# Performance work log

Hardware: AMD Instinct MI355X
Metric: run time of the kernel (lower is better)

Reference implementation:

```python
"""One inference step (1 layer) of a hybrid decoder with parallel head groups.

Each layer has a macaron pair of half-step SwiGLU FFNs around one token-mixing
sub-layer. The mixing sub-layer applies ONE combined input projection. Its columns
are split among the head groups of two causal mixers:
  A: sliding-window (128) grouped-query attention with per-head sinks and a
     shared T5 relative-position bias, computed in banded 128-query blocks.
  B: gated short convolution y = B * conv3(C * h) over 16 groups of 128 channels.
The two groups' outputs are concatenated and passed through ONE output projection.
Every sub-layer is pre-RMSNorm with adaLN shift / scale / gate from a
per-sequence conditioning vector c. One final RMSNorm is applied at the end.

Inputs:
  x_prompt (BATCH, SEQ, D_MODEL)        positions 0..SEQ-1
  x_sample (DEC_BATCH, DEC_SEQ, D_MODEL) positions PAST_LEN..PAST_LEN+DEC_SEQ-1
  c_prompt (BATCH, D_MODEL), c_sample (DEC_BATCH, D_MODEL)
  cache_k, cache_v (DEPTH, DEC_BATCH, WB, N_KV_HEADS, HEAD_DIM)
      window buffers, WB = min(WINDOW, PAST_LEN)
  state_conv (DEPTH, DEC_BATCH, CONV_WIDTH-1, CONV_DIM)
      last conv-input rows
Outputs (tuple):
  y_prompt (BATCH, SEQ, D_MODEL)
  y_sample (DEC_BATCH, DEC_SEQ, D_MODEL)
  k_win_prompt, v_win_prompt (DEPTH, BATCH, min(WINDOW, SEQ), N_KV_HEADS, HEAD_DIM)
  conv_prompt (DEPTH, BATCH, CONV_WIDTH-1, CONV_DIM)
  k_win_sample, v_win_sample (DEPTH, DEC_BATCH, WB, N_KV_HEADS, HEAD_DIM)
  conv_sample (DEPTH, DEC_BATCH, CONV_WIDTH-1, CONV_DIM)
"""
import math, functools
import jax, jax.numpy as jnp
from jax import lax

D_MODEL = 4096
BATCH = 1
SEQ = 8192
DEPTH = 1
DEC_BATCH = 128
DEC_SEQ = 8
PAST_LEN = 8192

HEAD_DIM = 128
ATTN_DIM = D_MODEL // 2
N_HEADS = ATTN_DIM // HEAD_DIM
N_KV_HEADS = 4
GQA_GROUP = N_HEADS // N_KV_HEADS
KV_DIM = N_KV_HEADS * HEAD_DIM
CONV_DIM = D_MODEL - ATTN_DIM
CONV_WIDTH = 3
WINDOW = 128
BLOCK = 128
N_BUCKETS = 32
MAX_DISTANCE = 128
D_FF = 11008
N_MOD = 9
PROJ_DIM = ATTN_DIM + 2 * KV_DIM + 3 * CONV_DIM
EPS = 1e-6
NEG = -1e30


def _rmsnorm(x, g):
    xf = x.astype(jnp.float32)
    y = xf * lax.rsqrt(jnp.mean(xf * xf, axis=-1, keepdims=True) + EPS)
    return (y * g.astype(jnp.float32)).astype(x.dtype)


def _modulate(h, shift, scale):
    return h * (1 + scale) + shift


def _swiglu(h, w1, w3, w2):
    return (jax.nn.silu(h @ w1) * (h @ w3)) @ w2


def _t5_bucket(dist):
    n = jnp.maximum(dist, 0)
    max_exact = N_BUCKETS // 2
    nf = jnp.maximum(n, 1).astype(jnp.float32)
    large = max_exact + (jnp.log(nf / max_exact) / math.log(MAX_DISTANCE / max_exact)
                         * (N_BUCKETS - max_exact)).astype(jnp.int32)
    large = jnp.minimum(large, N_BUCKETS - 1)
    return jnp.where(n < max_exact, n, large)


def _rel_bias(dist, table):
    b = jnp.moveaxis(table[_t5_bucket(dist)].astype(jnp.float32), -1, 0)
    return b.reshape(N_KV_HEADS, GQA_GROUP, *dist.shape)


def _sink_attention(q, k, v, bias, valid, sinks):
    s = jnp.einsum('...qhgd,...khd->...hgqk', q, k).astype(jnp.float32) * (HEAD_DIM ** -0.5) + bias
    s = jnp.where(valid, s, NEG)
    sk = sinks.astype(jnp.float32).reshape(N_KV_HEADS, GQA_GROUP, 1, 1)
    m = jnp.maximum(jnp.max(s, axis=-1, keepdims=True), sk)
    p = jnp.exp(s - m)
    denom = jnp.sum(p, axis=-1, keepdims=True) + jnp.exp(sk - m)
    p = (p / denom).astype(v.dtype)
    return jnp.einsum('...hgqk,...khd->...qhgd', p, v)


def _split(proj):
    cuts = [ATTN_DIM, ATTN_DIM + KV_DIM, ATTN_DIM + 2 * KV_DIM,
            ATTN_DIM + 2 * KV_DIM + CONV_DIM, ATTN_DIM + 2 * KV_DIM + 2 * CONV_DIM]
    return jnp.split(proj, cuts, axis=-1)


def _causal_conv(ucat, conv_w, s_len):
    y = ucat[:, 0:s_len] * conv_w[0]
    for j in range(1, CONV_WIDTH):
        y = y + ucat[:, j:j + s_len] * conv_w[j]
    return y


def _prompt_mixer(proj, sinks, conv_w, rel_bias):
    bp, s_len, _ = proj.shape
    q, k, v, gb, gc, hc = _split(proj)
    nb = s_len // BLOCK
    q = q.reshape(bp, nb, BLOCK, N_KV_HEADS, GQA_GROUP, HEAD_DIM)
    k = k.reshape(bp, s_len, N_KV_HEADS, HEAD_DIM)
    v = v.reshape(bp, s_len, N_KV_HEADS, HEAD_DIM)
    pad = ((0, 0), (1, 0), (0, 0), (0, 0), (0, 0))
    kb = k.reshape(bp, nb, BLOCK, N_KV_HEADS, HEAD_DIM)
    vb = v.reshape(bp, nb, BLOCK, N_KV_HEADS, HEAD_DIM)
    kk = jnp.concatenate([jnp.pad(kb, pad)[:, :-1], kb], axis=2)
    vv = jnp.concatenate([jnp.pad(vb, pad)[:, :-1], vb], axis=2)
    r = jnp.arange(BLOCK)
    cidx = jnp.arange(2 * BLOCK)
    dist = BLOCK + r[:, None] - cidx[None, :]
    kpos = (jnp.arange(nb)[:, None] - 1) * BLOCK + cidx[None, :]
    valid = ((dist >= 0) & (dist <= WINDOW))[None] & (kpos >= 0)[:, None, :]
    valid = valid[:, None, None]
    o = _sink_attention(q, kk, vv, _rel_bias(dist, rel_bias), valid, sinks)
    o = o.reshape(bp, s_len, ATTN_DIM)
    u = gc * hc
    upad = jnp.pad(u, ((0, 0), (CONV_WIDTH - 1, 0), (0, 0)))
    yc = gb * _causal_conv(upad, conv_w, s_len)
    wb = min(WINDOW, s_len)
    state = (k[:, s_len - wb:], v[:, s_len - wb:], u[:, s_len - (CONV_WIDTH - 1):])
    return jnp.concatenate([o, yc], axis=-1), state


def _sample_mixer(proj, ck, cv, cconv, sinks, conv_w, rel_bias):
    bd, s_len, _ = proj.shape
    wb = ck.shape[1]
    q, k, v, gb, gc, hc = _split(proj)
    q = q.reshape(bd, s_len, N_KV_HEADS, GQA_GROUP, HEAD_DIM)
    k = k.reshape(bd, s_len, N_KV_HEADS, HEAD_DIM)
    v = v.reshape(bd, s_len, N_KV_HEADS, HEAD_DIM)
    kk = jnp.concatenate([ck.astype(k.dtype), k], axis=1)
    vv = jnp.concatenate([cv.astype(v.dtype), v], axis=1)
    qpos = PAST_LEN + jnp.arange(s_len)
    kpos = jnp.concatenate([PAST_LEN - wb + jnp.arange(wb), qpos])
    dist = qpos[:, None] - kpos[None, :]
    valid = (dist >= 0) & (dist <= WINDOW) & (kpos >= 0)[None, :]
    o = _sink_attention(q, kk, vv, _rel_bias(dist, rel_bias), valid, sinks)
    o = o.reshape(bd, s_len, ATTN_DIM)
    u = gc * hc
    ucat = jnp.concatenate([cconv.astype(u.dtype), u], axis=1)
    yc = gb * _causal_conv(ucat, conv_w, s_len)
    state = (kk[:, -wb:], vv[:, -wb:], ucat[:, -(CONV_WIDTH - 1):])
    return jnp.concatenate([o, yc], axis=-1), state


def _layer(x, c, mix_fn, g1, w1a, w3a, w2a, g_mix, w_in, w_out, g2, w1b, w3b, w2b, w_ada, b_ada):
    mod = (jax.nn.silu(c) @ w_ada + b_ada).reshape(c.shape[0], N_MOD, D_MODEL)[:, :, None, :]
    h = _modulate(_rmsnorm(x, g1), mod[:, 0], mod[:, 1])
    x = x + 0.5 * mod[:, 2] * _swiglu(h, w1a, w3a, w2a)
    h = _modulate(_rmsnorm(x, g_mix), mod[:, 3], mod[:, 4])
    mixed, state = mix_fn(h @ w_in)
    x = x + mod[:, 5] * (mixed @ w_out)
    h = _modulate(_rmsnorm(x, g2), mod[:, 6], mod[:, 7])
    x = x + 0.5 * mod[:, 8] * _swiglu(h, w1b, w3b, w2b)
    return x, state


def setup_inputs(seed: int = 0) -> dict:
    key = jax.random.key(seed)
    ks = jax.random.split(key, 32)
    f32 = jnp.float32
    wb = min(WINDOW, PAST_LEN)
    nrm = lambda k, shape, s: jax.random.normal(k, shape, f32) * s
    gain = lambda k: 1.0 + 0.05 * jax.random.normal(k, (DEPTH, D_MODEL), f32)
    sd, sf = D_MODEL ** -0.5, D_FF ** -0.5
    return {
        "x_prompt": nrm(ks[0], (BATCH, SEQ, D_MODEL), 1.0),
        "x_sample": nrm(ks[1], (DEC_BATCH, DEC_SEQ, D_MODEL), 1.0),
        "c_prompt": nrm(ks[2], (BATCH, D_MODEL), 1.0),
        "c_sample": nrm(ks[3], (DEC_BATCH, D_MODEL), 1.0),
        "cache_k": nrm(ks[4], (DEPTH, DEC_BATCH, wb, N_KV_HEADS, HEAD_DIM), 1.0),
        "cache_v": nrm(ks[5], (DEPTH, DEC_BATCH, wb, N_KV_HEADS, HEAD_DIM), 1.0),
        "state_conv": nrm(ks[6], (DEPTH, DEC_BATCH, CONV_WIDTH - 1, CONV_DIM), 1.0),
        "rel_bias": nrm(ks[7], (N_BUCKETS, N_HEADS), 0.5),
        "g_ffn1": gain(ks[8]),
        "w1_ffn1": nrm(ks[9], (DEPTH, D_MODEL, D_FF), sd),
        "w3_ffn1": nrm(ks[10], (DEPTH, D_MODEL, D_FF), sd),
        "w2_ffn1": nrm(ks[11], (DEPTH, D_FF, D_MODEL), sf),
        "g_mix": gain(ks[12]),
        "w_in": nrm(ks[13], (DEPTH, D_MODEL, PROJ_DIM), sd),
        "sinks": nrm(ks[14], (DEPTH, N_HEADS), 1.0),
        "conv_w": nrm(ks[15], (DEPTH, CONV_WIDTH, CONV_DIM), CONV_WIDTH ** -0.5),
        "w_out": nrm(ks[16], (DEPTH, D_MODEL, D_MODEL), sd),
        "g_ffn2": gain(ks[17]),
        "w1_ffn2": nrm(ks[18], (DEPTH, D_MODEL, D_FF), sd),
        "w3_ffn2": nrm(ks[19], (DEPTH, D_MODEL, D_FF), sd),
        "w2_ffn2": nrm(ks[20], (DEPTH, D_FF, D_MODEL), sf),
        "w_ada": nrm(ks[21], (DEPTH, D_MODEL, N_MOD * D_MODEL), 0.5 * sd),
        "b_ada": nrm(ks[22], (DEPTH, N_MOD * D_MODEL), 0.02),
        "g_final": 1.0 + 0.05 * jax.random.normal(ks[23], (D_MODEL,), f32),
    }


def reference(x_prompt, x_sample, c_prompt, c_sample, cache_k, cache_v, state_conv, rel_bias,
              g_ffn1, w1_ffn1, w3_ffn1, w2_ffn1, g_mix, w_in, sinks, conv_w, w_out,
              g_ffn2, w1_ffn2, w3_ffn2, w2_ffn2, w_ada, b_ada, g_final):
    xp, xs = x_prompt, x_sample
    kp, vp, cp, ksn, vsn, csn = [], [], [], [], [], []
    for l in range(DEPTH):
        w = (g_ffn1[l], w1_ffn1[l], w3_ffn1[l], w2_ffn1[l], g_mix[l], w_in[l], w_out[l],
             g_ffn2[l], w1_ffn2[l], w3_ffn2[l], w2_ffn2[l], w_ada[l], b_ada[l])
        pmix = functools.partial(_prompt_mixer, sinks=sinks[l], conv_w=conv_w[l], rel_bias=rel_bias)
        smix = functools.partial(_sample_mixer, ck=cache_k[l], cv=cache_v[l], cconv=state_conv[l],
                                 sinks=sinks[l], conv_w=conv_w[l], rel_bias=rel_bias)
        xp, sp = _layer(xp, c_prompt, pmix, *w)
        xs, ss = _layer(xs, c_sample, smix, *w)
        kp.append(sp[0]); vp.append(sp[1]); cp.append(sp[2])
        ksn.append(ss[0]); vsn.append(ss[1]); csn.append(ss[2])
    y_prompt = _rmsnorm(xp, g_final)
    y_sample = _rmsnorm(xs, g_final)
    k_win_prompt, v_win_prompt, conv_prompt = jnp.stack(kp), jnp.stack(vp), jnp.stack(cp)
    k_win_sample, v_win_sample, conv_sample = jnp.stack(ksn), jnp.stack(vsn), jnp.stack(csn)
    return (y_prompt, y_sample, k_win_prompt, v_win_prompt, conv_prompt, k_win_sample, v_win_sample, conv_sample)
```

## Files before the change

kernel.hip:

```cpp
#include <hip/hip_runtime.h>
#include <cstdio>
#include <cstdint>
#ifndef PG8_LOADPRIO
#define PG8_LOADPRIO 0
#endif
namespace pg8 {
#define PG8_LAS __attribute__((address_space(3)))
typedef unsigned short bf16_t;
typedef short bf16x8 __attribute__((ext_vector_type(8)));
typedef float f32x4 __attribute__((ext_vector_type(4)));
typedef unsigned u32x4 __attribute__((ext_vector_type(4)));
typedef unsigned u32x2 __attribute__((ext_vector_type(2)));
typedef int i32x4 __attribute__((ext_vector_type(4)));
typedef int i32x8 __attribute__((ext_vector_type(8)));
__device__ __forceinline__ i32x8 cat8(bf16x8 lo, bf16x8 hi) { return __builtin_shufflevector(__builtin_bit_cast(i32x4, lo), __builtin_bit_cast(i32x4, hi), 0, 1, 2, 3, 4, 5, 6, 7); }
__device__ __forceinline__ unsigned cvt4_fp8(float a, float b, float c, float d) {
    a = __builtin_fminf(__builtin_fmaxf(a, -448.f), 448.f); b = __builtin_fminf(__builtin_fmaxf(b, -448.f), 448.f);
    c = __builtin_fminf(__builtin_fmaxf(c, -448.f), 448.f); d = __builtin_fminf(__builtin_fmaxf(d, -448.f), 448.f);
    int w = 0; w = __builtin_amdgcn_cvt_pk_fp8_f32(a, b, w, false); w = __builtin_amdgcn_cvt_pk_fp8_f32(c, d, w, true); return (unsigned)w; }
constexpr int BM = 256, BK = 64, HALF = 128, HTB = HALF * BK * 2  , STAGE_BYTES = 8 * HTB, NXCD = 8, WGM = 8;

__host__ __device__ __forceinline__ int lds_byte(int r, int c) { const int st = (r >> 4) * 2 + (c >> 5), rr = r & 15, cc = c & 31, ob = rr * 64 + cc * 2; return st * 1024 + (ob ^ (((ob >> 9) & 1) << 5)); }
__host__ __device__ __forceinline__ void stage_rc(int b, int& R, int& C) { const int st = b / 1024, sb = b % 1024, swz = sb ^ (((sb >> 9) & 1) << 5); R = (st >> 1) * 16 + swz / 64; C = (st & 1) * 32 + (swz % 64) / 2; }
__host__ __device__ __forceinline__ int perm32(int rho) { const int n = rho >> 4, i = rho & 15; return 8 * (i >> 2) + 4 * n + (i & 3); }
// ... 223 lines not shown
            for (int ai = 0; ai < 2; ++ai)
#pragma unroll
                for (int m = 0; m < 4; ++m) { const int r = u.pm * BM + ai * HALF + wr * 64 + m * 16 + fr;
                    const void* brow = (r < split_rows) ? rowptr(base_p, (size_t)r, ldc) : rowptr(base_s, (size_t)(r - split_rows), ldc);
                    const float* grow = mod + (size_t)((r < split_rows) ? 0 : 1 + ((r - split_rows) >> 3)) * modld + goff;
                    bf16_t* orow = out + (size_t)r * ldc;
#pragma unroll
                    for (int bj = 0; bj < 2; ++bj)
#pragma unroll
                        for (int n = 0; n < 2; ++n) { const int c = col0 + bj * HALF + n * 16;
                            const f32x4 b = ldb(brow, c), g = *(const f32x4*)(grow + c);
                            stq(orow + c, b + (g * gs) * acc[ai][bj][m][n]); }
                    asm volatile("" ::: "memory"); }
        }
    }
};
template <class Epi, class Sched, bool ALIGN_EPI = false, bool SP2 = false, bool FP8 = false, int DIAG = 0>
__device__ __forceinline__ void gemm_phase(PG8_LAS unsigned char* lds, const Gemm g, const Sched& S, const Epi& E) {
    const int tid = threadIdx.x, wid = __builtin_amdgcn_readfirstlane(tid >> 6), lane = tid & 63, wr = wid >> 2, wc = wid & 3, fr = lane & 15, fq = lane >> 4;
    const int K = g.K, nt = K / BK;
    unsigned voffA[2], voffB[2];
#pragma unroll
    for (int i = 0; i < 2; ++i) { int R, C; stage_rc(tid * 16 + i * 8192, R, C); const int Rb = Epi::PERM ? ((R & ~31) + perm32(R & 31)) : R;
        voffA[i] = (unsigned)(R * K + C) * 2u; voffB[i] = (unsigned)(Rb * K + C) * 2u; }
    const size_t kstep = (size_t)(BK * 2);
    const size_t hstep = (size_t)HALF * K * 2;
    const size_t tstep = 2 * hstep;
    const unsigned ldsw = (unsigned)wid * 1024u;
    const int aoff = lds_byte(wr * 64 + fr, fq * 8), boff = lds_byte(wc * 32 + fr, fq * 8);
#define PG8_SA(b, h) (((b) * 2 + (h)) * HTB)
#define PG8_SB(b, h) ((4 + (b) * 2 + (h)) * HTB)
#define PG8_STAGE(bufoff, gbase, voff) do { if constexpr (DIAG >= 1) break; _Pragma("unroll") for (int _i = 0; _i < 2; ++_i) \
        __builtin_amdgcn_global_load_lds((const unsigned*)((const char*)(gbase) + (voff)[_i]), (PG8_LAS unsigned*)(lds + (bufoff) + ldsw + _i * 8192), 16, 0, 0); } while (0)
#define PG8_LDA(dst, b, h) do { if constexpr (DIAG >= 2) break; _Pragma("unroll") for (int m = 0; m < 4; ++m) _Pragma("unroll") for (int k = 0; k < 2; ++k) dst[m][k] = *(const PG8_LAS bf16x8*)(lds + PG8_SA(b, h) + aoff + m * 2048 + k * 1024); } while (0)
#define PG8_LDB(dst, b, h) do { if constexpr (DIAG >= 2) break; _Pragma("unroll") for (int n = 0; n < 2; ++n) _Pragma("unroll") for (int k = 0; k < 2; ++k) dst[n][k] = *(const PG8_LAS bf16x8*)(lds + PG8_SB(b, h) + boff + n * 2048 + k * 1024); } while (0)
#define PG8_MMA(ai, bj, At, Bt) do { __builtin_amdgcn_s_setprio(1); _Pragma("unroll") for (int m = 0; m < 4; ++m) _Pragma("unroll") for (int n = 0; n < 2; ++n) { \
        if constexpr (FP8) { asm volatile("v_mfma_f32_16x16x128_f8f6f4 %0, %1, %2, %0" : "+v"(acc[ai][bj][m][n]) : "v"(cat8(Bt[n][0], Bt[n][1])), "v"(cat8(At[m][0], At[m][1]))); } \
        else { _Pragma("unroll") for (int k = 0; k < 2; ++k) acc[ai][bj][m][n] = __builtin_amdgcn_mfma_f32_16x16x32_bf16(Bt[n][k], At[m][k], acc[ai][bj][m][n], 0, 0, 0); } } __builtin_amdgcn_s_setprio(0); } while (0)
#define PG8_WAIT_V(n) asm volatile("s_waitcnt vmcnt(" #n ")" ::: "memory")
#define PG8_WAIT_L(n) asm volatile("s_waitcnt lgkmcnt(" #n ")" ::: "memory")
#define PG8_BAR __builtin_amdgcn_s_barrier()
#if PG8_LOADPRIO
#define PG8_LP_ON __builtin_amdgcn_s_setprio(PG8_LOADPRIO)
#define PG8_LP_OFF __builtin_amdgcn_s_setprio(0)
#else
#define PG8_LP_ON do {} while (0)
#define PG8_LP_OFF do {} while (0)
#endif
#define PG8_SCHED __builtin_amdgcn_sched_barrier(0)
    Unit cur, nxt; int ui = 0;
    if (!S.next(0, cur)) return;
    f32x4 acc[2][2][4][2];
#pragma unroll
    for (int a = 0; a < 2; ++a)
#pragma unroll
        for (int b = 0; b < 2; ++b)
#pragma unroll
            for (int m = 0; m < 4; ++m)
#pragma unroll
                for (int n = 0; n < 2; ++n) acc[a][b][m][n] = (f32x4){0.f, 0.f, 0.f, 0.f};
    bf16x8 At[4][2], B0[2][2], B1[2][2];
    if constexpr (DIAG >= 2) { _Pragma("unroll") for (int i = 0; i < 4; ++i) _Pragma("unroll") for (int k = 0; k < 2; ++k) At[i][k] = (bf16x8){0,0,0,0,0,0,0,0}; _Pragma("unroll") for (int i = 0; i < 2; ++i) _Pragma("unroll") for (int k = 0; k < 2; ++k) { B0[i][k] = (bf16x8){0,0,0,0,0,0,0,0}; B1[i][k] = (bf16x8){0,0,0,0,0,0,0,0}; } }
    const char* cA = (const char*)g.A + (size_t)cur.pm * tstep; const char* cB = (const char*)g.Bt + (size_t)cur.pn * tstep;
    int kb = 0, ke = nt; if constexpr (Sched::SK) { kb = cur.kb; ke = cur.ke; }
    const char* pA = cA + (size_t)kb * kstep; const char* pB = cB + (size_t)kb * kstep;
    S.a_ready(cur);
    if constexpr (SP2) {
        PG8_STAGE(PG8_SB(0, 0), pB, voffB); PG8_STAGE(PG8_SB(0, 1), pB + hstep, voffB); PG8_STAGE(PG8_SA(0, 0), pA, voffA); PG8_STAGE(PG8_SA(0, 1), pA + hstep, voffA);
        if (wr == 1) PG8_BAR;
        PG8_WAIT_V(2); PG8_BAR;
        PG8_STAGE(PG8_SB(1, 0), pB + kstep, voffB); PG8_STAGE(PG8_SA(1, 0), pA + kstep, voffA); PG8_STAGE(PG8_SB(1, 1), pB + hstep + kstep, voffB);
        PG8_WAIT_V(6); PG8_BAR;
    } else {
        PG8_STAGE(PG8_SB(0, 0), pB, voffB); PG8_STAGE(PG8_SA(0, 0), pA, voffA); PG8_STAGE(PG8_SB(0, 1), pB + hstep, voffB); PG8_STAGE(PG8_SA(0, 1), pA + hstep, voffA);
        if (wr == 1) PG8_BAR;
        PG8_WAIT_V(4); PG8_BAR;
        PG8_STAGE(PG8_SB(1, 0), pB + kstep, voffB); PG8_STAGE(PG8_SA(1, 0), pA + kstep, voffA); PG8_STAGE(PG8_SB(1, 1), pB + hstep + kstep, voffB);
        PG8_WAIT_V(6); PG8_BAR;
    }
    for (;;) {
        const bool has_next = S.next(ui + 1, nxt);
        const char* nA0 = has_next ? (const char*)g.A + (size_t)nxt.pm * tstep : cA; const char* nB0 = has_next ? (const char*)g.Bt + (size_t)nxt.pn * tstep : cB;
        int nkb = 0; if constexpr (Sched::SK) { if (has_next) nkb = nxt.kb; }
        const char* nA = nA0 + (size_t)nkb * kstep; const char* nB = nB0 + (size_t)nkb * kstep;
        for (int t = kb; t < ke; t += 2) {
            const bool last = (t == ke - 2);
            const char* a1 = cA + (size_t)(t + 1) * kstep;
            const char* a2 = last ? nA : cA + (size_t)(t + 2) * kstep; const char* b2 = last ? nB : cB + (size_t)(t + 2) * kstep;
            const char* a3 = a2 + kstep; const char* b3 = b2 + kstep;
            if (last && has_next) S.a_ready(nxt);
            if constexpr (SP2) {
            PG8_LP_ON; PG8_LDB(B0, 0, 0); PG8_LDB(B1, 0, 1); PG8_SCHED; PG8_LDA(At, 0, 0); PG8_STAGE(PG8_SA(1, 1), a1 + hstep, voffA);
            PG8_LP_OFF; PG8_WAIT_V(8); PG8_WAIT_L(0); PG8_BAR; PG8_MMA(0, 0, At, B0); PG8_MMA(0, 1, At, B1); PG8_BAR; PG8_SCHED;
            PG8_LP_ON; PG8_LDA(At, 0, 1); PG8_STAGE(PG8_SB(0, 0), b2, voffB); PG8_STAGE(PG8_SB(0, 1), b2 + hstep, voffB); PG8_STAGE(PG8_SA(0, 0), a2, voffA);
            PG8_LP_OFF; PG8_WAIT_V(8); PG8_WAIT_L(0); PG8_BAR; PG8_MMA(1, 0, At, B0); PG8_MMA(1, 1, At, B1); PG8_BAR; PG8_SCHED;
// ... 78 lines not shown
constexpr int NWAVES = 8;
constexpr int D = 4096, SEQ = 8192, DBATCH = 128, DSEQ = 8, MS = DBATCH * DSEQ, M = SEQ + MS;
constexpr int FF = 11008, NPROJ = 9216, NMOD = 9, MODW = NMOD * D, MODROWS = 256;
constexpr int C_K = 2048, C_V = 2560, C_GB = 3072, C_GC = 5120, C_HC = 7168;
constexpr int WIN = 128, NHEAD = 16;
constexpr float EPS = 1e-6f;
constexpr float S_H = 8.f, S_W13 = 512.f, S_T = 8.f, S_W2 = 512.f;
constexpr size_t O_YP = 0, O_YS = 33554432, O_KWP = 37748736, O_VWP = 37814272, O_CP = 37879808, O_KWS = 37883904, O_VWS = 46272512, O_CS = 54661120, O_END = 55185408;
enum { I_XP = 0, I_XS, I_CP, I_CS, I_CK, I_CV, I_SC, I_RB, I_G1, I_W1A, I_W3A, I_W2A, I_GM, I_WIN, I_SINK, I_CW, I_WOUT, I_G2, I_W1B, I_W3B, I_W2B, I_WADA, I_BADA, I_GF, N_IN };

constexpr size_t MiB = 1u << 20;
constexpr size_t al(size_t x) { return (x + MiB - 1) / MiB * MiB; }
constexpr size_t WS_CTL = 0, CTL_ZERO_BYTES = 1 * MiB;
constexpr size_t WS_W13A = 1 * MiB;
constexpr size_t WS_W2A  = WS_W13A + al((size_t)2 * FF * D * 2);
constexpr size_t WS_WIN  = WS_W2A + al((size_t)D * FF * 2);
constexpr size_t WS_WOUT = WS_WIN + al((size_t)NPROJ * D * 2);
constexpr size_t WS_W13B = WS_WOUT + al((size_t)D * D * 2);
constexpr size_t WS_W2B  = WS_W13B + al((size_t)2 * FF * D * 2);
constexpr size_t WS_WADA = WS_W2B + al((size_t)D * FF * 2);
constexpr size_t WS_CSI  = WS_WADA + al((size_t)MODW * D * 2);
constexpr size_t WS_MOD  = WS_CSI + al((size_t)MODROWS * D * 2);
constexpr size_t WS_X1   = WS_MOD + al((size_t)MODROWS * MODW * 4);
constexpr size_t WS_H    = WS_X1 + al((size_t)M * D * 4);
constexpr size_t WS_T    = WS_H + al((size_t)M * D * 2);
constexpr size_t WS_PROJ = WS_T + al((size_t)M * FF * 2);
constexpr size_t WS_MIX  = WS_PROJ + al((size_t)M * NPROJ * 2);
constexpr size_t WS_PART = WS_MIX + al((size_t)M * D * 2);
constexpr size_t WS_SKS  = WS_PART + al((size_t)4 * (DBATCH + 1) * 12288 * 4);
constexpr size_t WS_SKS2 = WS_SKS + (size_t)256 * 262144;
constexpr size_t WS_END  = WS_SKS2 + (size_t)256 * 262144;
constexpr int CW_TMO = 0, CW_CODE = 1, CW_BAR = 4096;
constexpr int CW_SK = 16384, CW_SK_STRIDE = 16384;
static_assert((size_t)(CW_SK + 8 * CW_SK_STRIDE) * 4 <= CTL_ZERO_BYTES, "stream-K counters inside the zeroed control region");

constexpr int RING_OFF = 0, RING_BYTES = 131072;
constexpr int SKLIST_OFF = 131072;
constexpr int LDSCTL_OFF = 143360, MISC_OFF = LDSCTL_OFF + 320;
constexpr int LDS_BYTES = 147456;
static_assert(MISC_OFF + 128 <= LDS_BYTES, "LDS map");

#define GAS __attribute__((address_space(1)))
#define LAS __attribute__((address_space(3)))
typedef unsigned short bf16;
typedef unsigned v4u __attribute__((ext_vector_type(4)));
typedef unsigned v2u __attribute__((ext_vector_type(2)));
typedef float f32x4 __attribute__((ext_vector_type(4)));
typedef float f32x16 __attribute__((ext_vector_type(16)));
typedef short bf16x8 __attribute__((ext_vector_type(8)));
typedef GAS unsigned gu32;
#define RLX_AGENT __ATOMIC_RELAXED, __HIP_MEMORY_SCOPE_AGENT
#define LDS_WAIT() asm volatile("s_waitcnt lgkmcnt(0)" ::: "memory")
#define VM_WAIT() asm volatile("s_waitcnt vmcnt(0)" ::: "memory")
__device__ __forceinline__ unsigned f2bf(float f) { unsigned u = __builtin_bit_cast(unsigned, f); return (u + 0x7fffu + ((u >> 16) & 1u)) >> 16; }
__device__ __forceinline__ unsigned pk2(float lo, float hi) { return f2bf(lo) | (f2bf(hi) << 16); }
__device__ __forceinline__ float bf_lo(unsigned w) { return __builtin_bit_cast(float, w << 16); }
__device__ __forceinline__ float bf_hi(unsigned w) { return __builtin_bit_cast(float, w & 0xffff0000u); }

#define XB_TMO      128
#define XB_XCNT(j)  (256  + 64 * (j))
#define XB_XSUB(j)  (1280 + 64 * (j))
#define XB_XGEN(j)  (2304 + 64 * (j))
#define XB_TOP      3328
#define XB_TOPGEN   3392
#define XCD_BAR_WORDS 3456
#define XB_SPIN_CAP (1u << 18)

// ... 135 lines not shown
__device__ __forceinline__ void csilu_phase(Frame& F, const Args& A) {
    const int gt = (F.vcu * NWAVES + F.wave) * 64 + F.lane, NGT = F.G * NWAVES * 64;
    bf16* cs = (bf16*)(A.ws + WS_CSI);
    for (int it = gt; it < 144 * D / 8; it += NGT) {
        const int row = it / (D / 8), c8 = (it % (D / 8)) * 8;
        v4u o = (v4u){0u, 0u, 0u, 0u};
        if (row <= DBATCH) {
            const float* src = (row == 0) ? A.in[I_CP] + c8 : A.in[I_CS] + (size_t)(row - 1) * D + c8;
            const f32x4 a = *(const GAS f32x4*)src, b = *(const GAS f32x4*)(src + 4);
            float v[8] = {a[0], a[1], a[2], a[3], b[0], b[1], b[2], b[3]};
#pragma unroll
            for (int j = 0; j < 8; ++j) v[j] = v[j] / (1.0f + __expf(-v[j]));
            o.x = pk2(v[0], v[1]); o.y = pk2(v[2], v[3]); o.z = pk2(v[4], v[5]); o.w = pk2(v[6], v[7]);
        }
        *(GAS v4u*)(cs + ((size_t)((c8 >> 5) * 9 + (row >> 4)) * 64 + ((c8 & 31) >> 3) * 16 + (row & 15)) * 8) = o;
    }
}
constexpr int MODI_SB = 2560, MODI_A_OFF = 8 * MODI_SB, MODI_A_BYTES = 9216;
__device__ __forceinline__ void mod_item256(Frame& F, const Args& A, int cg, int k0, int nsteps, float* dst, int ldd, int dcol0, const float* bias) {
    const int lane = F.lane, w = F.wave, n0 = 256 * cg + 32 * w, tid = F.tid;
    LAS unsigned char* sb = F.lds + w * MODI_SB;
    LAS unsigned char* la = F.lds + MODI_A_OFF;
    const bf16* CS = (const bf16*)(A.ws + WS_CSI);
    const int kp = lane >> 3, a8 = lane & 7, n4 = 4 * a8;
    const GAS char* Wb = (const GAS char*)(A.in[I_WADA] + (size_t)k0 * MODW + n0);
    const unsigned wlo = (unsigned)((2 * kp) * MODW + n4) * 4u;
    const GAS char* Cb = (const GAS char*)CS + (size_t)(k0 / 32) * 9216;
    const unsigned c1 = (unsigned)tid * 16u, c2 = (unsigned)(512 + (tid & 63)) * 16u;
    f32x4 acc[9][2];
#pragma unroll
    for (int mt = 0; mt < 9; ++mt)
#pragma unroll
        for (int j = 0; j < 2; ++j) acc[mt][j] = (f32x4){0.f, 0.f, 0.f, 0.f};
    f32x4 buf[4][4];
    v4u ar[2][2];
#define MODI_LOAD(b, s) do { _Pragma("unroll") for (int i = 0; i < 4; ++i) buf[b][i] = __builtin_nontemporal_load((const GAS f32x4*)(Wb + (size_t)(32 * (s) + 16 * (i >> 1) + (i & 1)) * (MODW * 4) + wlo)); } while (0)
#define MODI_ALOAD(r, s) do { const int s_ = (s) < nsteps ? (s) : nsteps - 1; ar[r][0] = *(const GAS v4u*)(Cb + (size_t)s_ * 9216 + c1); ar[r][1] = *(const GAS v4u*)(Cb + (size_t)s_ * 9216 + c2); } while (0)
#define MODI_AWRITE(r, s) do { *(LAS v4u*)(la + ((s) & 1) * MODI_A_BYTES + c1) = ar[r][0]; *(LAS v4u*)(la + ((s) & 1) * MODI_A_BYTES + c2) = ar[r][1]; } while (0)
    __syncthreads();
    MODI_ALOAD(0, 0); MODI_ALOAD(1, 1);
    MODI_LOAD(0, 0); MODI_LOAD(1, 1); MODI_LOAD(2, 2); MODI_LOAD(3, 3);
    MODI_AWRITE(0, 0);
    MODI_ALOAD(0, 2);
    __syncthreads();
#pragma unroll 1
    for (int s4 = 0; s4 < nsteps; s4 += 4) {
#pragma unroll
        for (int b = 0; b < 4; ++b) { const int s = s4 + b;
#pragma unroll
            for (int ip = 0; ip < 2; ++ip)
#pragma unroll
                for (int e = 0; e < 4; ++e) { const int n = n4 + e, k = 2 * kp + 16 * ip;
                    *(LAS unsigned*)(sb + n * 80 + (((k >> 3) ^ (a8 & 3)) * 16) + (k & 7) * 2) = pg8::cvt_pk_bf16(buf[b][2 * ip][e], buf[b][2 * ip + 1][e]); }
            asm volatile("" ::: "memory");
            { const int sn = (s + 4 < nsteps) ? s + 4 : nsteps - 1; MODI_LOAD(b, sn); }
            asm volatile("" ::: "memory");
            bf16x8 bfr[2];
#pragma unroll
            for (int j = 0; j < 2; ++j) { const int n = 16 * j + (lane & 15); bfr[j] = *(const LAS bf16x8*)(sb + n * 80 + (((lane >> 4) ^ ((n >> 2) & 3)) * 16)); }
#pragma unroll
            for (int mg = 0; mg < 3; ++mg) { bf16x8 af[3];
#pragma unroll
                for (int i = 0; i < 3; ++i) af[i] = *(const LAS bf16x8*)(la + (s & 1) * MODI_A_BYTES + (3 * mg + i) * 1024 + lane * 16);
#pragma unroll
                for (int i = 0; i < 3; ++i)
#pragma unroll
                    for (int j = 0; j < 2; ++j) acc[3 * mg + i][j] = __builtin_amdgcn_mfma_f32_16x16x32_bf16(af[i], bfr[j], acc[3 * mg + i][j], 0, 0, 0);
                asm volatile("" ::: "memory"); }
            MODI_AWRITE((b + 1) & 1, s + 1);
            asm volatile("" ::: "memory");
            MODI_ALOAD((b + 1) & 1, s + 3);
            __syncthreads();
        }
    }
#undef MODI_LOAD
#undef MODI_ALOAD
#undef MODI_AWRITE
    const int c0 = 32 * w + (lane & 15);
#pragma unroll
    for (int j = 0; j < 2; ++j) { const float bv = bias ? bias[256 * cg + c0 + 16 * j] : 0.f;
#pragma unroll
        for (int mt = 0; mt < 9; ++mt)
#pragma unroll
            for (int r = 0; r < 4; ++r) { const int row = 16 * mt + 4 * (lane >> 4) + r;
                if (row <= DBATCH) dst[(size_t)row * ldd + dcol0 + c0 + 16 * j] = acc[mt][j][r] + bv; } }
    LDS_WAIT();
}
__device__ __forceinline__ void mod_chunk_partials(Frame& F, const Args& A, int chunk, int rank, int nwg) {
    float* PART = (float*)(A.ws + WS_PART);
    for (int it = rank; it < 192; it += nwg) { const int cg = it >> 2, q = it & 3;
        mod_item256(F, A, 48 * chunk + cg, 1024 * q, 32, PART + (size_t)q * (DBATCH + 1) * 12288, 12288, 256 * cg, nullptr); }
}
__device__ __forceinline__ void mod_combine(Frame& F, const Args& A, int chunk) {
    const float* PART = (const float*)(A.ws + WS_PART); float* MOD = (float*)(A.ws + WS_MOD);
    const int gt = (F.vcu * NWAVES + F.wave) * 64 + F.lane, NGT = F.G * NWAVES * 64;
    constexpr int PS = (DBATCH + 1) * 12288;
    for (int i = gt; i < PS / 4; i += NGT) { const int r = (4 * i) / 12288, c = (4 * i) % 12288;
        const f32x4 s = (*(const GAS f32x4*)(PART + 4 * (size_t)i) + *(const GAS f32x4*)(PART + PS + 4 * (size_t)i)) + (*(const GAS f32x4*)(PART + 2 * (size_t)PS + 4 * (size_t)i) + *(const GAS f32x4*)(PART + 3 * (size_t)PS + 4 * (size_t)i));
        *(GAS f32x4*)(MOD + (size_t)r * MODW + 12288 * chunk + c) = s + *(const GAS f32x4*)(A.in[I_BADA] + 12288 * chunk + c); }
}

template <bool FP8OUT>
__device__ __forceinline__ void normmod_store(bf16* H, int m, int lane, int j, f32x4 h) {
    if constexpr (FP8OUT) { ((GAS unsigned*)((unsigned char*)H + (size_t)m * D) + lane)[64 * j] = pg8::cvt4_fp8(h.x * S_H, h.y * S_H, h.z * S_H, h.w * S_H); }
    else { v2u w; w.x = pg8::cvt_pk_bf16(h.x, h.y); w.y = pg8::cvt_pk_bf16(h.z, h.w); ((GAS v2u*)(H + (size_t)m * D) + lane)[64 * j] = w; }
}
template <bool XBF16> __device__ __forceinline__ f32x4 ldx4(const void* rowp, int q) {
    if constexpr (XBF16) { const v2u w = ((const GAS v2u*)rowp)[q]; return (f32x4){bf_lo(w.x), bf_hi(w.x), bf_lo(w.y), bf_hi(w.y)}; }
    else return ((const GAS f32x4*)rowp)[q];
}
template <bool XBF16> __device__ __forceinline__ const void* xrowp(const void* base, size_t r) { if constexpr (XBF16) return (const bf16*)base + r * D; else return (const float*)base + r * D; }
template <bool FP8OUT, bool XBF16>
__device__ __forceinline__ void normmod_phase(Frame& F, const void* xp, const void* xs, const float* g, const float* mod, int ish, int isc, bf16* H) {
    const int gw = F.vcu * NWAVES + F.wave, NGW = F.G * NWAVES, lane = F.lane;
    LAS f32x4* lgs = (LAS f32x4*)F.lds; LAS f32x4* lsh = (LAS f32x4*)(F.lds + D * 4);
    for (int i = F.tid; i < D / 4; i += NWAVES * 64) { const f32x4 gg = *((const GAS f32x4*)g + i), sc = *((const GAS f32x4*)(mod + (size_t)isc * D) + i);
        lgs[i] = gg * (sc + 1.0f); lsh[i] = *((const GAS f32x4*)(mod + (size_t)ish * D) + i); }
    __syncthreads();
    if (gw < SEQ) {
        f32x4 cur[16], nx[16];
#pragma unroll
        for (int j = 0; j < 16; ++j) cur[j] = ldx4<XBF16>(xrowp<XBF16>(xp, (size_t)gw), lane + 64 * j);
#pragma unroll 1
        for (int m = gw; m < SEQ; m += NGW) {
            asm volatile("" ::: "memory");
            const int mn = (m + NGW < SEQ) ? m + NGW : m;
#pragma unroll
            for (int j = 0; j < 16; ++j) nx[j] = ldx4<XBF16>(xrowp<XBF16>(xp, (size_t)mn), lane + 64 * j);
            float s = 0.f;
#pragma unroll
            for (int j = 0; j < 16; ++j) s += (cur[j].x * cur[j].x + cur[j].y * cur[j].y) + (cur[j].z * cur[j].z + cur[j].w * cur[j].w);
            const float rstd = 1.0f / sqrtf(wave_sum(s) * (1.f / D) + EPS);
// ... 231 lines not shown
__global__ void __launch_bounds__(NWAVES * 64, 2) mk_fwd(Args args) {
    extern __shared__ __attribute__((aligned(16))) unsigned char lds[];
    Frame F;
    F.lds = (LAS unsigned char*)lds;
    F.MISC = (volatile LAS unsigned*)(F.lds + MISC_OFF);
    F.tid = threadIdx.x; F.lane = F.tid & 63; F.wave = __builtin_amdgcn_readfirstlane(F.tid >> 6);
    F.G = gridDim.x; { const int bx = blockIdx.x; F.vcu = (F.G % 8 == 0) ? (bx % 8) * (F.G / 8) + bx / 8 : bx; }
    unsigned char* ws = args.ws;
    F.ctl = (gu32*)(ws + WS_CTL);
    for (int u = F.tid; u < (LDS_BYTES - LDSCTL_OFF) / 4; u += NWAVES * 64) ((LAS unsigned*)(F.lds + LDSCTL_OFF))[u] = 0u;
    __syncthreads();
    XcdBarrier bar = xcd_barrier_post((unsigned*)(F.ctl + CW_BAR), F.MISC + 8);
    const int lo = args.ph_lo, hi = args.ph_hi;
#define IN(k) (lo <= (k) && (k) < hi)
#ifndef PROBE_PHASE
#define PROBE_PHASE -1
#endif
#define REPS(k) ((PROBE_PHASE == (k)) ? 2 : 1)
#define SEAM(k) do { if (IN(k) && IN((k) + 1)) xcd_barrier(bar); } while (0)
    bf16* W13A = (bf16*)(ws + WS_W13A); bf16* W2A = (bf16*)(ws + WS_W2A); bf16* WINT = (bf16*)(ws + WS_WIN); bf16* WOUT = (bf16*)(ws + WS_WOUT);
    bf16* W13B = (bf16*)(ws + WS_W13B); bf16* W2B = (bf16*)(ws + WS_W2B); bf16* WADA = (bf16*)(ws + WS_WADA); bf16* CSI = (bf16*)(ws + WS_CSI);
    float* MOD = (float*)(ws + WS_MOD); bf16* X1 = (bf16*)(ws + WS_X1);     bf16* H = (bf16*)(ws + WS_H); bf16* T = (bf16*)(ws + WS_T);
    bf16* PROJ = (bf16*)(ws + WS_PROJ); bf16* MIX = (bf16*)(ws + WS_MIX);
    const int cb = (int)blockIdx.x;

    if (IN(0)) {
#pragma unroll
        for (int rep = 0; rep < REPS(0); ++rep) { if (rep) xcd_barrier(bar);  csilu_phase(F, args); { const int rank = F.vcu * NWAVES + F.wave, nw = F.G * NWAVES; conv_job<JOB_W1A>(F, args, rank, nw); conv_job<JOB_W3A>(F, args, rank, nw); conv_job<JOB_WIN>(F, args, rank, nw); }  } } SEAM(0);
    if (IN(1)) {
#pragma unroll
        for (int rep = 0; rep < REPS(1); ++rep) { if (rep) xcd_barrier(bar); mod_chunk_partials(F, args, 0, F.vcu, F.G); } } SEAM(1);
    if (IN(2)) {
#pragma unroll
        for (int rep = 0; rep < REPS(2); ++rep) { if (rep) xcd_barrier(bar);  mod_combine(F, args, 0); xcd_barrier(bar); normmod_phase<true, false>(F, args.in[I_XP], args.in[I_XS], args.in[I_G1], MOD, 0, 1, H);  } } SEAM(2);
    if (IN(3)) {
#pragma unroll
        for (int rep = 0; rep < REPS(3); ++rep) { if (rep) xcd_barrier(bar);  pg8::Gemm g{H, W13A, M, 2 * FF, D / 2}; pg8::StaticOrder S; S.init(M, 2 * FF, F.G, cb);
        pg8::EpiSwiGLU8 E{(unsigned char*)T, FF, 1.0f / (S_H * S_W13), S_T};
        #if UP_CUT
#pragma unroll 1
        for (int sb = 0; sb < S.nwg; sb += UP_CUT) { if (sb) xcd_barrier(bar); S.sub(sb, (sb + 2 * UP_CUT > S.nwg) ? S.nwg : sb + UP_CUT);
            pg8::gemm_phase<pg8::EpiSwiGLU8, pg8::StaticOrder, PG8_ALIGN, PG8_SP2, true>(F.lds + RING_OFF, g, S, E); if (sb + 2 * UP_CUT > S.nwg) break; }
#else
        pg8::gemm_phase<pg8::EpiSwiGLU8, pg8::StaticOrder, PG8_ALIGN, PG8_SP2, true>(F.lds + RING_OFF, g, S, E);
#endif
#if PROBE_GEMM
        { xcd_barrier(bar); pg8::DegenOrder S2; S2.init(M, 2 * FF, F.G, cb); pg8::EpiNull E2{(float*)(ws + WS_PART)};
          pg8::gemm_phase<pg8::EpiNull, pg8::DegenOrder, PG8_ALIGN, PG8_SP2, true, PROBE_GEMM - 1>(F.lds + RING_OFF, g, S2, E2); xcd_barrier(bar); }
#endif
        if (rep == 0) { const int left = ((M / 256) * (2 * FF / 256)) % F.G;
            if (cb >= left) { const int rank = (cb - left) * NWAVES + F.wave, nw = (F.G - left) * NWAVES; conv_job<JOB_W2A>(F, args, rank, nw); } } } } SEAM(3);
    if (IN(4)) {
#pragma unroll
        for (int rep = 0; rep < REPS(4); ++rep) { if (rep) xcd_barrier(bar);  pg8::Gemm g{T, W2A, M, D, FF / 2}; pg8::StaticOrder S; S.init(M, D, F.G, cb);
        pg8::EpiResid<true, false> E{args.in[I_XP], args.in[I_XS], X1, MOD, D, MODW, 2 * D, SEQ, 0.5f / (S_T * S_W2)};
        pg8::gemm_phase<pg8::EpiResid<true, false>, pg8::StaticOrder, PG8_ALIGN, PG8_SP2, true>(F.lds + RING_OFF, g, S, E);
        if (rep == 0) { const int left = ((M / 256) * (D / 256)) % F.G;
            if (cb >= left) { const int ir = cb - left, ni = F.G - left;
                mod_chunk_partials(F, args, 1, ir, ni); __syncthreads(); {     const int rank = ir * NWAVES + F.wave, nw = ni * NWAVES; conv_job<JOB_W1B>(F, args, rank, nw); } } } } } SEAM(4);
    if (IN(5)) { mod_combine(F, args, 1); xcd_barrier(bar); normmod_phase<false, true>(F, X1, X1 + (size_t)SEQ * D, args.in[I_GM], MOD, 3, 4, H); } SEAM(5);
    if (IN(6)) {
#pragma unroll
        for (int rep = 0; rep < REPS(6); ++rep) { if (rep) xcd_barrier(bar);  pg8::Gemm g{H, WINT, M, NPROJ, D}; pg8::StaticOrder S; S.init(M, NPROJ, F.G, cb);
        pg8::EpiBf16 E{PROJ, NPROJ};
        pg8::gemm_phase<pg8::EpiBf16, pg8::StaticOrder, PG8_ALIGN, PG8_SP2>(F.lds + RING_OFF, g, S, E);
        if (rep == 0) { const int left = ((M / 256) * (NPROJ / 256)) % F.G;
            if (cb >= left) { const int ir = cb - left, ni = F.G - left;
                mod_chunk_partials(F, args, 2, ir, ni); __syncthreads(); { const int rank = ir * NWAVES + F.wave, nw = ni * NWAVES; conv_job<JOB_WOUT>(F, args, rank, nw); conv_job<JOB_W3B>(F, args, rank, nw); } } } } } SEAM(6);
    if (IN(7)) {
#pragma unroll
        for (int rep = 0; rep < REPS(7); ++rep) { if (rep) xcd_barrier(bar);  att::mixer_phase(F, args);  } } SEAM(7);
    if (IN(8)) { pg8::Gemm g{MIX, WOUT, M, D, D}; pg8::StaticOrder S; S.init(M, D, F.G, cb);
        pg8::EpiResid<true, true> E{X1, X1 + (size_t)SEQ * D, X1, MOD, D, MODW, 5 * D, SEQ, 1.0f};
        pg8::gemm_phase<pg8::EpiResid<true, true>, pg8::StaticOrder, PG8_ALIGN, PG8_SP2>(F.lds + RING_OFF, g, S, E);
        { const int left = ((M / 256) * (D / 256)) % F.G;
            if (cb >= left) { const int rank = (cb - left) * NWAVES + F.wave, nw = (F.G - left) * NWAVES; conv_job<JOB_W2B>(F, args, rank, nw); } } } SEAM(8);
    if (IN(9)) { mod_combine(F, args, 2); xcd_barrier(bar); normmod_phase<true, true>(F, X1, X1 + (size_t)SEQ * D, args.in[I_G2], MOD, 6, 7, H); } SEAM(9);
    if (IN(10)) { pg8::Gemm g{H, W13B, M, 2 * FF, D / 2}; pg8::ListOrder S; { pg8::SkOrder K; K.init(M, 2 * FF, D / 2, F.G, cb); S.list = (const LAS int*)(F.lds + SKLIST_OFF); S.n = pg8::sk_build_list(K, (LAS int*)(F.lds + SKLIST_OFF)); }
        S.slots = (float*)(ws + WS_SKS); S.counters = (unsigned*)(F.ctl + CW_SK + 0 * CW_SK_STRIDE);
        pg8::EpiSwiGLU8 E{(unsigned char*)T, FF, 1.0f / (S_H * S_W13), S_T};
        pg8::gemm_phase<pg8::EpiSwiGLU8, pg8::ListOrder, PG8_ALIGN, PG8_SP2, true>(F.lds + RING_OFF, g, S, E); } SEAM(10);
    if (IN(11)) { pg8::Gemm g{T, W2B, M, D, FF / 2}; pg8::ListOrder S; { pg8::SkOrder K; K.init(M, D, FF / 2, F.G, cb); S.list = (const LAS int*)(F.lds + SKLIST_OFF); S.n = pg8::sk_build_list(K, (LAS int*)(F.lds + SKLIST_OFF)); }
        S.slots = (float*)(ws + WS_SKS2); S.counters = (unsigned*)(F.ctl + CW_SK + 1 * CW_SK_STRIDE);
        pg8::EpiResid<false, true> E{X1, X1 + (size_t)SEQ * D, X1, MOD, D, MODW, 8 * D, SEQ, 0.5f / (S_T * S_W2)};
        pg8::gemm_phase<pg8::EpiResid<false, true>, pg8::ListOrder, PG8_ALIGN, PG8_SP2, true>(F.lds + RING_OFF, g, S, E); } SEAM(11);
    if (IN(12)) { final_norm_phase(F, X1, args.in[I_GF], args.out); }
#undef IN
#undef SEAM
}

extern "C" void kernel_launch(void* const* d_in, const int* in_sizes, int n_in, void* d_out, int out_size, void* d_ws, size_t ws_size, hipStream_t stream) {
    static int grid = 0;
    if (grid == 0) {
        if (n_in != N_IN || (size_t)out_size != O_END || ws_size < WS_END) { fprintf(stderr, "kernel_launch: unexpected shapes: n_in %d out %d ws %zu (need %zu)\n", n_in, out_size, ws_size, (size_t)WS_END); grid = -1; return; }
        int dev = 0, cus = 0, per_cu = 0;
        if (hipGetDevice(&dev) != hipSuccess || hipDeviceGetAttribute(&cus, hipDeviceAttributeMultiprocessorCount, dev) != hipSuccess) { grid = -1; return; }
        if (hipFuncSetAttribute((const void*)mk_fwd, hipFuncAttributeMaxDynamicSharedMemorySize, LDS_BYTES) != hipSuccess) { fprintf(stderr, "kernel_launch: hipFuncSetAttribute failed\n"); grid = -1; return; }
        if (hipOccupancyMaxActiveBlocksPerMultiprocessor(&per_cu, (const void*)mk_fwd, NWAVES * 64, LDS_BYTES) != hipSuccess || per_cu < 1) { fprintf(stderr, "kernel_launch: occupancy query says %d\n", per_cu); }
        (void)hipGetLastError();
        grid = cus;
    }
    if (grid < 0) return;
    if (hipMemsetAsync((char*)d_ws + WS_CTL, 0, CTL_ZERO_BYTES, stream) != hipSuccess) return;
    Args a{};
    for (int i = 0; i < N_IN; ++i) a.in[i] = (const float*)d_in[i];
    a.out = (float*)d_out; a.ws = (unsigned char*)d_ws;
#if MK_PER_PHASE
    for (int p = 0; p < N_PHASES; ++p) { a.ph_lo = p; a.ph_hi = p + 1; hipLaunchKernelGGL(mk_fwd, dim3(grid), dim3(NWAVES * 64), LDS_BYTES, stream, a); }
#else
    a.ph_lo = 0; a.ph_hi = N_PHASES;
// ... 6 lines not shown
```

Measured before the change: 3.606 ms.

## Fuse adaLN partial combine into last-arriving workgroup via atomic counters

Replaces the separate grid-wide mod_combine pass and its following xcd_barrier with a per-column-group atomic counter. The fourth K-quarter workgroup to finish a group sums the partials and writes the modulation vector. This removes a full-grid combine phase and a barrier from three seams, at the cost of fences, extra __syncthreads per item and serialized combine work on the last arriver. It also halves the prefetch depth of the mod weight stream (4 to 2 buffers) to cut register use, and adds a DIAG==4 diagnostic mode that skips the MFMAs.

```diff
diff --git a/kernel.hip b/kernel.hip
--- a/kernel.hip
+++ b/kernel.hip
@@ -279,9 +279,9 @@
 #define PG8_SB(b, h) ((4 + (b) * 2 + (h)) * HTB)
 #define PG8_STAGE(bufoff, gbase, voff) do { if constexpr (DIAG >= 1) break; _Pragma("unroll") for (int _i = 0; _i < 2; ++_i) \
         __builtin_amdgcn_global_load_lds((const unsigned*)((const char*)(gbase) + (voff)[_i]), (PG8_LAS unsigned*)(lds + (bufoff) + ldsw + _i * 8192), 16, 0, 0); } while (0)
-#define PG8_LDA(dst, b, h) do { if constexpr (DIAG >= 2) break; _Pragma("unroll") for (int m = 0; m < 4; ++m) _Pragma("unroll") for (int k = 0; k < 2; ++k) dst[m][k] = *(const PG8_LAS bf16x8*)(lds + PG8_SA(b, h) + aoff + m * 2048 + k * 1024); } while (0)
-#define PG8_LDB(dst, b, h) do { if constexpr (DIAG >= 2) break; _Pragma("unroll") for (int n = 0; n < 2; ++n) _Pragma("unroll") for (int k = 0; k < 2; ++k) dst[n][k] = *(const PG8_LAS bf16x8*)(lds + PG8_SB(b, h) + boff + n * 2048 + k * 1024); } while (0)
-#define PG8_MMA(ai, bj, At, Bt) do { __builtin_amdgcn_s_setprio(1); _Pragma("unroll") for (int m = 0; m < 4; ++m) _Pragma("unroll") for (int n = 0; n < 2; ++n) { \
+#define PG8_LDA(dst, b, h) do { if constexpr (DIAG == 2 || DIAG == 3) break; _Pragma("unroll") for (int m = 0; m < 4; ++m) _Pragma("unroll") for (int k = 0; k < 2; ++k) dst[m][k] = *(const PG8_LAS bf16x8*)(lds + PG8_SA(b, h) + aoff + m * 2048 + k * 1024); } while (0)
+#define PG8_LDB(dst, b, h) do { if constexpr (DIAG == 2 || DIAG == 3) break; _Pragma("unroll") for (int n = 0; n < 2; ++n) _Pragma("unroll") for (int k = 0; k < 2; ++k) dst[n][k] = *(const PG8_LAS bf16x8*)(lds + PG8_SB(b, h) + boff + n * 2048 + k * 1024); } while (0)
+#define PG8_MMA(ai, bj, At, Bt) do { if constexpr (DIAG == 4) { _Pragma("unroll") for (int m = 0; m < 4; ++m) asm volatile("" :: "v"(cat8(At[m][0], At[m][1]))); _Pragma("unroll") for (int n = 0; n < 2; ++n) asm volatile("" :: "v"(cat8(Bt[n][0], Bt[n][1]))); break; } __builtin_amdgcn_s_setprio(1); _Pragma("unroll") for (int m = 0; m < 4; ++m) _Pragma("unroll") for (int n = 0; n < 2; ++n) { \
         if constexpr (FP8) { asm volatile("v_mfma_f32_16x16x128_f8f6f4 %0, %1, %2, %0" : "+v"(acc[ai][bj][m][n]) : "v"(cat8(Bt[n][0], Bt[n][1])), "v"(cat8(At[m][0], At[m][1]))); } \
         else { _Pragma("unroll") for (int k = 0; k < 2; ++k) acc[ai][bj][m][n] = __builtin_amdgcn_mfma_f32_16x16x32_bf16(Bt[n][k], At[m][k], acc[ai][bj][m][n], 0, 0, 0); } } __builtin_amdgcn_s_setprio(0); } while (0)
 #define PG8_WAIT_V(n) asm volatile("s_waitcnt vmcnt(" #n ")" ::: "memory")
@@ -307,7 +307,7 @@
 #pragma unroll
                 for (int n = 0; n < 2; ++n) acc[a][b][m][n] = (f32x4){0.f, 0.f, 0.f, 0.f};
     bf16x8 At[4][2], B0[2][2], B1[2][2];
-    if constexpr (DIAG >= 2) { _Pragma("unroll") for (int i = 0; i < 4; ++i) _Pragma("unroll") for (int k = 0; k < 2; ++k) At[i][k] = (bf16x8){0,0,0,0,0,0,0,0}; _Pragma("unroll") for (int i = 0; i < 2; ++i) _Pragma("unroll") for (int k = 0; k < 2; ++k) { B0[i][k] = (bf16x8){0,0,0,0,0,0,0,0}; B1[i][k] = (bf16x8){0,0,0,0,0,0,0,0}; } }
+    if constexpr (DIAG == 2 || DIAG == 3) { _Pragma("unroll") for (int i = 0; i < 4; ++i) _Pragma("unroll") for (int k = 0; k < 2; ++k) At[i][k] = (bf16x8){0,0,0,0,0,0,0,0}; _Pragma("unroll") for (int i = 0; i < 2; ++i) _Pragma("unroll") for (int k = 0; k < 2; ++k) { B0[i][k] = (bf16x8){0,0,0,0,0,0,0,0}; B1[i][k] = (bf16x8){0,0,0,0,0,0,0,0}; } }
     const char* cA = (const char*)g.A + (size_t)cur.pm * tstep; const char* cB = (const char*)g.Bt + (size_t)cur.pn * tstep;
     int kb = 0, ke = nt; if constexpr (Sched::SK) { kb = cur.kb; ke = cur.ke; }
     const char* pA = cA + (size_t)kb * kstep; const char* pB = cB + (size_t)kb * kstep;
@@ -452,7 +452,8 @@
 constexpr size_t WS_END  = WS_SKS2 + (size_t)256 * 262144;
 constexpr int CW_TMO = 0, CW_CODE = 1, CW_BAR = 4096;
 constexpr int CW_SK = 16384, CW_SK_STRIDE = 16384;
-static_assert((size_t)(CW_SK + 8 * CW_SK_STRIDE) * 4 <= CTL_ZERO_BYTES, "stream-K counters inside the zeroed control region");
+constexpr int CW_MODC = CW_SK + 4 * CW_SK_STRIDE;
+static_assert((size_t)(CW_SK + 8 * CW_SK_STRIDE) * 4 <= CTL_ZERO_BYTES && CW_MODC + 64 * 144 <= CW_SK + 8 * CW_SK_STRIDE, "stream-K / adaLN counters inside the zeroed control region");
 
 constexpr int RING_OFF = 0, RING_BYTES = 131072;
 constexpr int SKLIST_OFF = 131072;
@@ -654,28 +655,28 @@
     for (int mt = 0; mt < 9; ++mt)
 #pragma unroll
         for (int j = 0; j < 2; ++j) acc[mt][j] = (f32x4){0.f, 0.f, 0.f, 0.f};
-    f32x4 buf[4][4];
+    f32x4 buf[2][4];
     v4u ar[2][2];
 #define MODI_LOAD(b, s) do { _Pragma("unroll") for (int i = 0; i < 4; ++i) buf[b][i] = __builtin_nontemporal_load((const GAS f32x4*)(Wb + (size_t)(32 * (s) + 16 * (i >> 1) + (i & 1)) * (MODW * 4) + wlo)); } while (0)
 #define MODI_ALOAD(r, s) do { const int s_ = (s) < nsteps ? (s) : nsteps - 1; ar[r][0] = *(const GAS v4u*)(Cb + (size_t)s_ * 9216 + c1); ar[r][1] = *(const GAS v4u*)(Cb + (size_t)s_ * 9216 + c2); } while (0)
 #define MODI_AWRITE(r, s) do { *(LAS v4u*)(la + ((s) & 1) * MODI_A_BYTES + c1) = ar[r][0]; *(LAS v4u*)(la + ((s) & 1) * MODI_A_BYTES + c2) = ar[r][1]; } while (0)
     __syncthreads();
     MODI_ALOAD(0, 0); MODI_ALOAD(1, 1);
-    MODI_LOAD(0, 0); MODI_LOAD(1, 1); MODI_LOAD(2, 2); MODI_LOAD(3, 3);
+    MODI_LOAD(0, 0); MODI_LOAD(1, 1);
     MODI_AWRITE(0, 0);
     MODI_ALOAD(0, 2);
     __syncthreads();
 #pragma unroll 1
-    for (int s4 = 0; s4 < nsteps; s4 += 4) {
-#pragma unroll
-        for (int b = 0; b < 4; ++b) { const int s = s4 + b;
+    for (int s4 = 0; s4 < nsteps; s4 += 2) {
+#pragma unroll
+        for (int b = 0; b < 2; ++b) { const int s = s4 + b;
 #pragma unroll
             for (int ip = 0; ip < 2; ++ip)
 #pragma unroll
                 for (int e = 0; e < 4; ++e) { const int n = n4 + e, k = 2 * kp + 16 * ip;
                     *(LAS unsigned*)(sb + n * 80 + (((k >> 3) ^ (a8 & 3)) * 16) + (k & 7) * 2) = pg8::cvt_pk_bf16(buf[b][2 * ip][e], buf[b][2 * ip + 1][e]); }
             asm volatile("" ::: "memory");
-            { const int sn = (s + 4 < nsteps) ? s + 4 : nsteps - 1; MODI_LOAD(b, sn); }
+            { const int sn = (s + 2 < nsteps) ? s + 2 : nsteps - 1; MODI_LOAD(b, sn); }
             asm volatile("" ::: "memory");
             bf16x8 bfr[2];
 #pragma unroll
@@ -708,18 +709,34 @@
                 if (row <= DBATCH) dst[(size_t)row * ldd + dcol0 + c0 + 16 * j] = acc[mt][j][r] + bv; } }
     LDS_WAIT();
 }
+__device__ __forceinline__ void mod_group_finish(Frame& F, const Args& A, int chunk, int cg) {
+    asm volatile("s_waitcnt vmcnt(0)" ::: "memory");
+    __syncthreads();
+    if (threadIdx.x == 0) {
+        __builtin_amdgcn_fence(__ATOMIC_RELEASE, "agent");
+        asm volatile("s_waitcnt vmcnt(0)" ::: "memory");
+        const unsigned old = __hip_atomic_fetch_add((unsigned*)(F.ctl + CW_MODC + 64 * (48 * chunk + cg)), 1u, __ATOMIC_RELAXED, __HIP_MEMORY_SCOPE_AGENT);
+        if (old == 3u) { __builtin_amdgcn_fence(__ATOMIC_ACQUIRE, "agent"); asm volatile("s_waitcnt vmcnt(0)" ::: "memory"); }
+        F.MISC[0] = (old == 3u) ? 1u : 0u;
+    }
+    __syncthreads();
+    if (F.MISC[0] != 0u) {
+        const float* PART = (const float*)(A.ws + WS_PART); float* MOD = (float*)(A.ws + WS_MOD);
+        constexpr size_t PS = (size_t)(DBATCH + 1) * 12288;
+#pragma unroll 1
+        for (int i = threadIdx.x; i < (DBATCH + 1) * 64; i += NWAVES * 64) { const int r = i >> 6, c = 256 * cg + 4 * (i & 63);
+            const float* p = PART + (size_t)r * 12288 + c;
+            const f32x4 s = (*(const GAS f32x4*)p + *(const GAS f32x4*)(p + PS)) + (*(const GAS f32x4*)(p + 2 * PS) + *(const GAS f32x4*)(p + 3 * PS));
+            *(GAS f32x4*)(MOD + (size_t)r * MODW + 12288 * chunk + c) = s + *(const GAS f32x4*)(A.in[I_BADA] + 12288 * chunk + c); }
+    }
+    __syncthreads();
+}
 __device__ __forceinline__ void mod_chunk_partials(Frame& F, const Args& A, int chunk, int rank, int nwg) {
-    float* PART = (float*)(A.ws + WS_PART);
-    for (int it = rank; it < 192; it += nwg) { const int cg = it >> 2, q = it & 3;
-        mod_item256(F, A, 48 * chunk + cg, 1024 * q, 32, PART + (size_t)q * (DBATCH + 1) * 12288, 12288, 256 * cg, nullptr); }
-}
-__device__ __forceinline__ void mod_combine(Frame& F, const Args& A, int chunk) {
-    const float* PART = (const float*)(A.ws + WS_PART); float* MOD = (float*)(A.ws + WS_MOD);
-    const int gt = (F.vcu * NWAVES + F.wave) * 64 + F.lane, NGT = F.G * NWAVES * 64;
-    constexpr int PS = (DBATCH + 1) * 12288;
-    for (int i = gt; i < PS / 4; i += NGT) { const int r = (4 * i) / 12288, c = (4 * i) % 12288;
-        const f32x4 s = (*(const GAS f32x4*)(PART + 4 * (size_t)i) + *(const GAS f32x4*)(PART + PS + 4 * (size_t)i)) + (*(const GAS f32x4*)(PART + 2 * (size_t)PS + 4 * (size_t)i) + *(const GAS f32x4*)(PART + 3 * (size_t)PS + 4 * (size_t)i));
-        *(GAS f32x4*)(MOD + (size_t)r * MODW + 12288 * chunk + c) = s + *(const GAS f32x4*)(A.in[I_BADA] + 12288 * chunk + c); }
+#pragma unroll 1
+    for (int it = rank; it < 192; it += nwg) {
+        mod_item256(F, A, 48 * chunk + (it >> 2), 1024 * (it & 3), 32, (float*)(A.ws + WS_PART) + (size_t)(it & 3) * ((size_t)(DBATCH + 1) * 12288), 12288, 256 * (it >> 2), nullptr);
+        mod_group_finish(F, A, chunk, it >> 2);
+    }
 }
 
 template <bool FP8OUT>
@@ -1017,7 +1034,7 @@
         for (int rep = 0; rep < REPS(1); ++rep) { if (rep) xcd_barrier(bar); mod_chunk_partials(F, args, 0, F.vcu, F.G); } } SEAM(1);
     if (IN(2)) {
 #pragma unroll
-        for (int rep = 0; rep < REPS(2); ++rep) { if (rep) xcd_barrier(bar);  mod_combine(F, args, 0); xcd_barrier(bar); normmod_phase<true, false>(F, args.in[I_XP], args.in[I_XS], args.in[I_G1], MOD, 0, 1, H);  } } SEAM(2);
+        for (int rep = 0; rep < REPS(2); ++rep) { if (rep) xcd_barrier(bar);  normmod_phase<true, false>(F, args.in[I_XP], args.in[I_XS], args.in[I_G1], MOD, 0, 1, H);  } } SEAM(2);
     if (IN(3)) {
 #pragma unroll
         for (int rep = 0; rep < REPS(3); ++rep) { if (rep) xcd_barrier(bar);  pg8::Gemm g{H, W13A, M, 2 * FF, D / 2}; pg8::StaticOrder S; S.init(M, 2 * FF, F.G, cb);
@@ -1043,7 +1060,7 @@
         if (rep == 0) { const int left = ((M / 256) * (D / 256)) % F.G;
             if (cb >= left) { const int ir = cb - left, ni = F.G - left;
                 mod_chunk_partials(F, args, 1, ir, ni); __syncthreads(); {     const int rank = ir * NWAVES + F.wave, nw = ni * NWAVES; conv_job<JOB_W1B>(F, args, rank, nw); } } } } } SEAM(4);
-    if (IN(5)) { mod_combine(F, args, 1); xcd_barrier(bar); normmod_phase<false, true>(F, X1, X1 + (size_t)SEQ * D, args.in[I_GM], MOD, 3, 4, H); } SEAM(5);
+    if (IN(5)) { normmod_phase<false, true>(F, X1, X1 + (size_t)SEQ * D, args.in[I_GM], MOD, 3, 4, H); } SEAM(5);
     if (IN(6)) {
 #pragma unroll
         for (int rep = 0; rep < REPS(6); ++rep) { if (rep) xcd_barrier(bar);  pg8::Gemm g{H, WINT, M, NPROJ, D}; pg8::StaticOrder S; S.init(M, NPROJ, F.G, cb);
@@ -1060,7 +1077,7 @@
         pg8::gemm_phase<pg8::EpiResid<true, true>, pg8::StaticOrder, PG8_ALIGN, PG8_SP2>(F.lds + RING_OFF, g, S, E);
         { const int left = ((M / 256) * (D / 256)) % F.G;
             if (cb >= left) { const int rank = (cb - left) * NWAVES + F.wave, nw = (F.G - left) * NWAVES; conv_job<JOB_W2B>(F, args, rank, nw); } } } SEAM(8);
-    if (IN(9)) { mod_combine(F, args, 2); xcd_barrier(bar); normmod_phase<true, true>(F, X1, X1 + (size_t)SEQ * D, args.in[I_G2], MOD, 6, 7, H); } SEAM(9);
+    if (IN(9)) { normmod_phase<true, true>(F, X1, X1 + (size_t)SEQ * D, args.in[I_G2], MOD, 6, 7, H); } SEAM(9);
     if (IN(10)) { pg8::Gemm g{H, W13B, M, 2 * FF, D / 2}; pg8::ListOrder S; { pg8::SkOrder K; K.init(M, 2 * FF, D / 2, F.G, cb); S.list = (const LAS int*)(F.lds + SKLIST_OFF); S.n = pg8::sk_build_list(K, (LAS int*)(F.lds + SKLIST_OFF)); }
         S.slots = (float*)(ws + WS_SKS); S.counters = (unsigned*)(F.ctl + CW_SK + 0 * CW_SK_STRIDE);
         pg8::EpiSwiGLU8 E{(unsigned char*)T, FF, 1.0f / (S_H * S_W13), S_T};
```

Result: no change. 3.584 ms (-0.6%).
